# Kernel tuning notes

Hardware: AMD Instinct MI355X
Metric: run time of the kernel (lower is better)

Reference implementation:

```python
"""One inference step of a 1-layer hybrid streaming encoder (Griffin-style parallel branches).

Each layer: RMSNorm -> one combined input projection whose columns are split among
  (a) stick-breaking attention (8 heads x 64, no softmax, no positional encoding, strictly causal per frame)
  (b) short gated convolution mixer (512 channels: y = B * conv3(C * x_in), causal depthwise width 3)
  (c) two per-channel sigmoid branch gates (D_MODEL wide each);
each branch is projected to D_MODEL, merged by its gate, then one output projection; residual add;
RMSNorm -> squared-ReLU MLP (4*D_MODEL); residual add; per-layer input embedding p[i] projected to
D_MODEL and gated by sigmoid of a projection of the RMSNormed residual; residual add. Final RMSNorm.

Inputs:
  x_prompt (BATCH, SEQ, D_MODEL), x_sample (DEC_BATCH, DEC_SEQ, D_MODEL)
  p_prompt (DEPTH, BATCH, SEQ, 256), p_sample (DEPTH, DEC_BATCH, DEC_SEQ, 256)
  cache_k, cache_v (DEPTH, DEC_BATCH, PAST_LEN, N_HEADS, HEAD_DIM)  K/V rows of the cached frames
  cache_conv (DEPTH, DEC_BATCH, CONV_K-1, CONV_WIDTH)              last conv input rows
Output tuple:
  (y_prompt (BATCH, SEQ, D_MODEL),
   y_sample (DEC_BATCH, DEC_SEQ, D_MODEL),
   k_prompt (DEPTH, BATCH, SEQ, N_HEADS, HEAD_DIM), v_prompt (same),
   conv_prompt (DEPTH, BATCH, CONV_K-1, CONV_WIDTH),
   k_sample (DEPTH, DEC_BATCH, DEC_SEQ, N_HEADS, HEAD_DIM), v_sample (same),
   conv_sample (DEPTH, DEC_BATCH, CONV_K-1, CONV_WIDTH))
"""
import math
import jax, jax.numpy as jnp
from jax import lax
import numpy as np

D_MODEL = 1024
BATCH = 4
SEQ = 8192
DEPTH = 1
DEC_BATCH = 32
DEC_SEQ = 32
PAST_LEN = 2048

N_HEADS = 8
HEAD_DIM = 64
SB_WIDTH = N_HEADS * HEAD_DIM
CONV_WIDTH = 512
CONV_K = 3
PLE_DIM = 256
D_FF = 4 * D_MODEL
Q_BLOCK = 128
EPS = 1e-6
SPLITS = tuple(int(s) for s in np.cumsum([SB_WIDTH, SB_WIDTH, SB_WIDTH, CONV_WIDTH, CONV_WIDTH, CONV_WIDTH, D_MODEL]))
N_PROJ = 3 * SB_WIDTH + 3 * CONV_WIDTH + 2 * D_MODEL


def rmsnorm(x, g):
    xf = x.astype(jnp.float32)
    y = xf * lax.rsqrt(jnp.mean(xf * xf, axis=-1, keepdims=True) + EPS)
    return y.astype(x.dtype) * g


def stick_breaking(q, k, v, q_pos, k_pos):
    """q (B,Tq,H,D), k/v (B,Tk,H,D), q_pos (Tq,), k_pos (Tk,). Strictly causal (s < t).
    A[t,s] = beta[t,s] * prod_{s<j<t} (1 - beta[t,j]), in log space."""
    scale = 1.0 / math.sqrt(HEAD_DIM)
    z = jnp.einsum('bqhd,bkhd->bhqk', q.astype(jnp.float32), k.astype(jnp.float32)) * scale
    mask = k_pos[None, :] < q_pos[:, None]
    log_1m = jnp.where(mask, jax.nn.log_sigmoid(-z), 0.0)
    tail = lax.cumsum(log_1m, axis=3, reverse=True) - log_1m
    a = jnp.where(mask, jnp.exp(jax.nn.log_sigmoid(z) + tail), 0.0)
    out = jnp.einsum('bhqk,bkhd->bqhd', a, v.astype(jnp.float32))
    return out.astype(v.dtype)


def sb_prompt(q, k, v):
    """Sweep 128-query blocks over the whole prompt; keys are all prompt frames (masked)."""
    b, t, h, d = q.shape
    nb = t // Q_BLOCK
    qb = q.reshape(b, nb, Q_BLOCK, h, d).swapaxes(0, 1)
    pos = jnp.arange(t, dtype=jnp.int32).reshape(nb, Q_BLOCK)
    kpos = jnp.arange(t, dtype=jnp.int32)
    out = lax.map(lambda a: stick_breaking(a[0], k, v, a[1], kpos), (qb, pos))
    return out.swapaxes(0, 1).reshape(b, t, h, d)


def causal_conv(u, buf, w):
    """Depthwise causal conv of width CONV_K. u (B,T,C), buf (B,CONV_K-1,C), w (CONV_K,C)."""
    t = u.shape[1]
    up = jnp.concatenate([buf, u], axis=1)
    y = sum(w[j] * up[:, j:j + t] for j in range(CONV_K))
    return y, up[:, -(CONV_K - 1):]


def layer(x, p, attend, conv_buf, g_mix, w_in, conv_w, w_attn_out, w_conv_out, w_o,
          g_ffn, w_up, w_down, g_ple, w_ple_gate, w_ple):
    b, t, _ = x.shape
    h = rmsnorm(x, g_mix)
    proj = h @ w_in
    q, k, v, cb, cc, cx, ga, gc = jnp.split(proj, SPLITS, axis=-1)
    q = q.reshape(b, t, N_HEADS, HEAD_DIM)
    k = k.reshape(b, t, N_HEADS, HEAD_DIM)
    v = v.reshape(b, t, N_HEADS, HEAD_DIM)
    y_attn = attend(q, k, v).reshape(b, t, SB_WIDTH) @ w_attn_out
    conv_out, new_buf = causal_conv(cc * cx, conv_buf, conv_w)
    y_conv = (cb * conv_out) @ w_conv_out
    merged = jax.nn.sigmoid(ga) * y_attn + jax.nn.sigmoid(gc) * y_conv
    x = x + merged @ w_o
    f = jnp.square(jax.nn.relu(rmsnorm(x, g_ffn) @ w_up)) @ w_down
    x = x + f
    x = x + jax.nn.sigmoid(rmsnorm(x, g_ple) @ w_ple_gate) * (p @ w_ple)
    return x, k, v, new_buf


def setup_inputs(seed: int = 0) -> dict:
    key = jax.random.key(seed)
    ks = jax.random.split(key, 24)
    f32 = jnp.float32
    n = lambda k, shape, s: jax.random.normal(k, shape, f32) * s
    return {
        "x_prompt": n(ks[0], (BATCH, SEQ, D_MODEL), 1.0),
        "x_sample": n(ks[1], (DEC_BATCH, DEC_SEQ, D_MODEL), 1.0),
        "p_prompt": n(ks[2], (DEPTH, BATCH, SEQ, PLE_DIM), 1.0),
        "p_sample": n(ks[3], (DEPTH, DEC_BATCH, DEC_SEQ, PLE_DIM), 1.0),
        "cache_k": n(ks[4], (DEPTH, DEC_BATCH, PAST_LEN, N_HEADS, HEAD_DIM), 1.0),
        "cache_v": n(ks[5], (DEPTH, DEC_BATCH, PAST_LEN, N_HEADS, HEAD_DIM), 1.0),
        "cache_conv": n(ks[6], (DEPTH, DEC_BATCH, CONV_K - 1, CONV_WIDTH), 1.0),
        "g_mix": 1.0 + n(ks[7], (DEPTH, D_MODEL), 0.02),
        "w_in": n(ks[8], (DEPTH, D_MODEL, N_PROJ), D_MODEL ** -0.5),
        "conv_w": n(ks[9], (DEPTH, CONV_K, CONV_WIDTH), CONV_K ** -0.5),
        "w_attn_out": n(ks[10], (DEPTH, SB_WIDTH, D_MODEL), SB_WIDTH ** -0.5),
        "w_conv_out": n(ks[11], (DEPTH, CONV_WIDTH, D_MODEL), CONV_WIDTH ** -0.5),
        "w_o": n(ks[12], (DEPTH, D_MODEL, D_MODEL), D_MODEL ** -0.5),
        "g_ffn": 1.0 + n(ks[13], (DEPTH, D_MODEL), 0.02),
        "w_up": n(ks[14], (DEPTH, D_MODEL, D_FF), D_MODEL ** -0.5),
        "w_down": n(ks[15], (DEPTH, D_FF, D_MODEL), D_FF ** -0.5),
        "g_ple": 1.0 + n(ks[16], (DEPTH, D_MODEL), 0.02),
        "w_ple_gate": n(ks[17], (DEPTH, D_MODEL, D_MODEL), D_MODEL ** -0.5),
        "w_ple": n(ks[18], (DEPTH, PLE_DIM, D_MODEL), PLE_DIM ** -0.5),
        "g_final": 1.0 + n(ks[19], (D_MODEL,), 0.02),
    }


def reference(x_prompt, x_sample, p_prompt, p_sample, cache_k, cache_v, cache_conv,
              g_mix, w_in, conv_w, w_attn_out, w_conv_out, w_o,
              g_ffn, w_up, w_down, g_ple, w_ple_gate, w_ple, g_final):
    xp, xs = x_prompt, x_sample
    kp_l, vp_l, cp_l, ks_l, vs_l, cs_l = [], [], [], [], [], []
    for i in range(DEPTH):
        w = (g_mix[i], w_in[i], conv_w[i], w_attn_out[i], w_conv_out[i], w_o[i],
             g_ffn[i], w_up[i], w_down[i], g_ple[i], w_ple_gate[i], w_ple[i])
        buf0 = jnp.zeros((xp.shape[0], CONV_K - 1, CONV_WIDTH), xp.dtype)
        xp, kp, vp, cp = layer(xp, p_prompt[i], sb_prompt, buf0, *w)
        ck, cv = cache_k[i], cache_v[i]
        past = ck.shape[1]

        def sb_sample(q, k, v, ck=ck, cv=cv, past=past):
            t = q.shape[1]
            kk = jnp.concatenate([ck, k], axis=1)
            vv = jnp.concatenate([cv, v], axis=1)
            q_pos = past + jnp.arange(t, dtype=jnp.int32)
            k_pos = jnp.arange(past + t, dtype=jnp.int32)
            return stick_breaking(q, kk, vv, q_pos, k_pos)

        xs, ks_, vs_, cs = layer(xs, p_sample[i], sb_sample, cache_conv[i], *w)
        kp_l.append(kp); vp_l.append(vp); cp_l.append(cp)
        ks_l.append(ks_); vs_l.append(vs_); cs_l.append(cs)
    y_prompt = rmsnorm(xp, g_final)
    y_sample = rmsnorm(xs, g_final)
    return (y_prompt, y_sample,
            jnp.stack(kp_l), jnp.stack(vp_l), jnp.stack(cp_l),
            jnp.stack(ks_l), jnp.stack(vs_l), jnp.stack(cs_l))
```

## Files before the change

### kernel.hip

```cpp
#include <hip/hip_runtime.h>
#include <hip/hip_cooperative_groups.h>
#include <cstdio>
#include <cstdint>
namespace cg = cooperative_groups;

#define DI __device__ __forceinline__
typedef unsigned short bf16_t;
typedef short bf16x8 __attribute__((ext_vector_type(8)));
typedef float f32x4 __attribute__((ext_vector_type(4)));
typedef float f32x2 __attribute__((ext_vector_type(2)));
typedef float f32x16 __attribute__((ext_vector_type(16)));
typedef unsigned u32x4 __attribute__((ext_vector_type(4)));
typedef unsigned u32x2 __attribute__((ext_vector_type(2)));
typedef __bf16 bf16v2 __attribute__((ext_vector_type(2)));

constexpr int D = 1024, NPROJ = 5120, MP = 32768, MS = 1024, M = MP + MS, SEQ = 8192, DSEQ = 32, PAST = 2048;
constexpr int NH = 8, HD = 64, SBW = 512, CW = 512, PLE = 256, DFF = 4096, P4W = 4096;
constexpr float EPS = 1e-6f;
constexpr size_t O_Y = 0, O_KP = (size_t)M * D, O_VP = O_KP + (size_t)MP * SBW, O_CP = O_VP + (size_t)MP * SBW,
                 O_KS = O_CP + 4 * 2 * CW, O_VS = O_KS + (size_t)MS * SBW, O_CS = O_VS + (size_t)MS * SBW;
constexpr size_t W_IN = 0, W_AO = W_IN + (size_t)NPROJ * D * 2, W_CO = W_AO + (size_t)D * SBW * 2, W_O = W_CO + (size_t)D * CW * 2,
                 W_UP = W_O + (size_t)D * D * 2, W_DN = W_UP + (size_t)DFF * D * 2, W_PG = W_DN + (size_t)D * DFF * 2,
                 W_PL = W_PG + (size_t)D * D * 2, W_RS0 = W_PL + (size_t)D * PLE * 2, W_SS = W_RS0 + (size_t)M * 4,
                 W_PB = W_SS + (size_t)3 * M * 4, W_RA = W_PB + (size_t)M * PLE * 2, W_RB = W_RA + (size_t)M * D * 2,
                 W_RC = W_RB + (size_t)M * D * 2, W_BAR = W_RC + (size_t)M * P4W * 2, W_PE = W_BAR + 16384, W_END = W_PE + (size_t)M * D * 2;

struct Params {
  const float *x_p, *x_s, *p_p, *p_s, *cache_k, *cache_v, *cache_conv;
  const float *g_mix, *w_in, *conv_w, *w_ao, *w_co, *w_o, *g_ffn, *w_up, *w_dn, *g_ple, *w_pg, *w_pl, *g_final;
  float* out; unsigned char* ws;
};

extern __shared__ __attribute__((aligned(16))) unsigned char dyn_lds[];

DI unsigned pk2(float lo, float hi) { f32x2 f = {lo, hi}; bf16v2 b = __builtin_convertvector(f, bf16v2); return __builtin_bit_cast(unsigned, b); }
DI float bf2f(unsigned h16) { return __uint_as_float(h16 << 16); }
DI float bflo(unsigned u) { return __uint_as_float(u << 16); }
DI float bfhi(unsigned u) { return __uint_as_float(u & 0xffff0000u); }
DI bf16x8 cvt8(f32x4 a, f32x4 b) { u32x4 u = {pk2(a.x, a.y), pk2(a.z, a.w), pk2(b.x, b.y), pk2(b.z, b.w)}; return __builtin_bit_cast(bf16x8, u); }
DI float sigmoidf_(float v) { return 1.f / (1.f + __expf(-v)); }
DI float wave_sum(float v) {
#pragma unroll
  for (int o = 1; o < 64; o <<= 1) v += __shfl_xor(v, o);
  return v;
}

constexpr int BM = 256, BK = 64, HALF = 128, NXCD = 8, WGM = 8, HT = HALF * BK, SHM_B = 8 * HT * 2;
DI int lds_byte(int r, int c) { int st = (r >> 4) * 2 + (c >> 5), rr = r & 15, cc = c & 31, ob = rr * 64 + cc * 2; return st * 1024 + (ob ^ (((ob >> 9) & 1) << 5)); }
DI void stage_rc(int b, int& R, int& C) { int st = b / 1024, sb = b % 1024, swz = sb ^ (((sb >> 9) & 1) << 5); R = (st >> 1) * 16 + swz / 64; C = (st & 1) * 32 + (swz % 64) / 2; }

DI bool tile_order(int i, int G, int c, int nM, int nN, int& pm, int& pn) {
  const int nwg = nM * nN; const long L = (long)i * G + c; if (L >= nwg) return false;
  int wgid = (int)L; { const int q = nwg / NXCD, r = nwg % NXCD, xcd = wgid % NXCD, off = wgid / NXCD; wgid = (xcd < r ? xcd * (q + 1) : r * (q + 1) + (xcd - r) * q) + off; }
  const int nig = WGM * nN, gid = wgid / nig, fm = gid * WGM, gsz = (nM - fm) < WGM ? (nM - fm) : WGM;
  pm = fm + ((wgid % nig) % gsz); pn = (wgid % nig) / gsz; return true;
}

typedef f32x4 acc_t[2][2][4][2];
DI void gemm_kloop(const bf16_t* __restrict__ A, const bf16_t* __restrict__ Bt, const int K, const int brow, const int bcol, acc_t& acc) {
  bf16_t* shm = (bf16_t*)dyn_lds;
  int tid = threadIdx.x; asm volatile("" : "+v"(tid));
#define SA(b, h) (shm + ((b) * 2 + (h)) * HT)
#define SB(b, h) (shm + (4 + (b) * 2 + (h)) * HT)
#define STAGE(P, BASE, br, kt) do { const char* _ub = (const char*)(BASE) + ((size_t)(br) * K + (size_t)(kt) * BK) * 2; \
    __builtin_amdgcn_global_load_lds((const unsigned*)(_ub + voff0), (unsigned*)((char*)(P) + wbase), 16, 0, 0); \
    __builtin_amdgcn_global_load_lds((const unsigned*)(_ub + voff1), (unsigned*)((char*)(P) + wbase + 8192), 16, 0, 0); } while (0)
#define LDA(dst, b, h) for (int m = 0; m < 4; ++m) for (int k = 0; k < 2; ++k) \
    dst[m][k] = *reinterpret_cast<const bf16x8*>((char*)SA(b, h) + lds_byte(wr * 64 + m * 16 + fr, k * 32 + fq * 8))
#define LDB(dst, b, h) for (int n = 0; n < 2; ++n) for (int k = 0; k < 2; ++k) \
    dst[n][k] = *reinterpret_cast<const bf16x8*>((char*)SB(b, h) + lds_byte(wc * 32 + n * 16 + fr, k * 32 + fq * 8))
#define MMA(ai, bj, At_, Bt_) do { __builtin_amdgcn_s_setprio(1); \
    for (int m = 0; m < 4; ++m) for (int n = 0; n < 2; ++n) for (int k = 0; k < 2; ++k) \
      acc[ai][bj][m][n] = __builtin_amdgcn_mfma_f32_16x16x32_bf16(Bt_[n][k], At_[m][k], acc[ai][bj][m][n], 0, 0, 0); \
    __builtin_amdgcn_s_setprio(0); } while (0)
#define WAIT_V(n) asm volatile("s_waitcnt vmcnt(" #n ")" ::: "memory")
#define WAIT_L(n) asm volatile("s_waitcnt lgkmcnt(" #n ")" ::: "memory")
#define BAR __builtin_amdgcn_s_barrier()
#define SCHED __builtin_amdgcn_sched_barrier(0)
  const int wid = tid >> 6, lane = tid & 63, wr = wid >> 2, wc = wid & 3, fr = lane & 15, fq = lane >> 4;
  bf16x8 At[4][2], B0[2][2], B1[2][2];
  const int nt = K / BK;
  const int wbase = __builtin_amdgcn_readfirstlane((tid & ~63) * 16);
  unsigned voff0, voff1;
  { int r_, c_; stage_rc(tid * 16, r_, c_); voff0 = (unsigned)(r_ * K + c_) * 2u; stage_rc(tid * 16 + 8192, r_, c_); voff1 = (unsigned)(r_ * K + c_) * 2u; }
  STAGE(SB(0, 0), Bt, bcol, 0); STAGE(SA(0, 0), A, brow, 0);
  STAGE(SB(0, 1), Bt, bcol + HALF, 0); STAGE(SA(0, 1), A, brow + HALF, 0);
  if (wr == 1) BAR;
  WAIT_V(4); BAR;
  STAGE(SB(1, 0), Bt, bcol, 1); STAGE(SA(1, 0), A, brow, 1); STAGE(SB(1, 1), Bt, bcol + HALF, 1);
  WAIT_V(6); BAR;
  for (int t = 0; t < nt - 2; t += 2) {
    LDB(B0, 0, 0); SCHED; LDA(At, 0, 0); STAGE(SA(1, 1), A, brow + HALF, t + 1);
    WAIT_L(8); BAR; WAIT_L(0); MMA(0, 0, At, B0); BAR; SCHED;
    LDB(B1, 0, 1); STAGE(SB(0, 0), Bt, bcol, t + 2);
    BAR; WAIT_L(0); MMA(0, 1, At, B1); BAR;
    LDA(At, 0, 1); STAGE(SA(0, 0), A, brow, t + 2);
    BAR; WAIT_L(0); MMA(1, 0, At, B0); BAR; SCHED;
    STAGE(SB(0, 1), Bt, bcol + HALF, t + 2);
    WAIT_V(6); BAR; MMA(1, 1, At, B1); BAR;
    LDB(B0, 1, 0); SCHED; LDA(At, 1, 0); STAGE(SA(0, 1), A, brow + HALF, t + 2);
    WAIT_L(8); BAR; WAIT_L(0); MMA(0, 0, At, B0); BAR; SCHED;
    LDB(B1, 1, 1); STAGE(SB(1, 0), Bt, bcol, t + 3);
    BAR; WAIT_L(0); MMA(0, 1, At, B1); BAR;
    LDA(At, 1, 1); STAGE(SA(1, 0), A, brow, t + 3);
    BAR; WAIT_L(0); MMA(1, 0, At, B0); BAR; SCHED;
    STAGE(SB(1, 1), Bt, bcol + HALF, t + 3);
    WAIT_V(6); BAR; MMA(1, 1, At, B1); BAR;
  }
  { LDB(B0, 0, 0); LDA(At, 0, 0); STAGE(SA(1, 1), A, brow + HALF, nt - 1);
    BAR; WAIT_L(0); MMA(0, 0, At, B0); BAR;
    LDB(B1, 0, 1); BAR; WAIT_L(0); MMA(0, 1, At, B1); BAR;
    LDA(At, 0, 1); WAIT_V(4); BAR; WAIT_L(0); MMA(1, 0, At, B0); MMA(1, 1, At, B1); BAR; }
  { LDB(B0, 1, 0); LDA(At, 1, 0); WAIT_V(2); BAR; WAIT_L(0); MMA(0, 0, At, B0); BAR;
    LDB(B1, 1, 1); WAIT_V(0); BAR; WAIT_L(0); MMA(0, 1, At, B1); BAR;
    LDA(At, 1, 1); BAR; WAIT_L(0); MMA(1, 0, At, B0); MMA(1, 1, At, B1); BAR; }
  if (wr == 0) BAR;
}
template <class F>
DI void epi_call(acc_t& acc, const int brow, const int bcol, const F& f) {
  int tid2 = threadIdx.x, brow2 = brow, bcol2 = bcol;
  asm volatile("" : "+v"(tid2), "+s"(brow2), "+s"(bcol2));
  const int wid2 = tid2 >> 6, lane2 = tid2 & 63;
  f(acc, brow2, bcol2, wid2 >> 2, wid2 & 3, lane2 & 15, lane2 >> 4);
}
template <class Epi>
DI void gemm_tile(const bf16_t* __restrict__ A, const bf16_t* __restrict__ Bt, const int K, const int brow, const int bcol, const Epi& epi) {
  acc_t acc = {};
  gemm_kloop(A, Bt, K, brow, bcol, acc);
  epi_call(acc, brow, bcol, epi);
}

template <class Epi>
DI void gemm_phase(const bf16_t* A, const bf16_t* Bt, int Mrows, int N, int K, const Epi& epi) {
  const int nM = Mrows / BM, nN = N / BM;
  for (int i = 0;; ++i) {
    int pm, pn; if (!tile_order(i, gridDim.x, blockIdx.x, nM, nN, pm, pn)) break;
    gemm_tile(A, Bt, K, pm * BM, pn * BM, epi);
  }
}

DI void st_bf16x4(bf16_t* p, f32x4 v) { u32x2 u = {pk2(v.x, v.y), pk2(v.z, v.w)}; *(u32x2*)p = u; }
DI f32x4 ld_bf16x4(const bf16_t* p) { u32x2 u = *(const u32x2*)p; f32x4 v = {bflo(u.x), bfhi(u.x), bflo(u.y), bfhi(u.y)}; return v; }

#define EPI_ROWS for (int ai = 0; ai < 2; ++ai) for (int m = 0; m < 4; ++m)
#define EPI_COLS for (int bj = 0; bj < 2; ++bj) for (int n = 0; n < 2; ++n)
#define EPI_BJ for (int bj = 0; bj < 2; ++bj)
#define EPI_ROW (brow + ai * HALF + wr * 64 + m * 16 + fr)
#define EPI_COL (bcol + bj * HALF + wc * 32 + n * 16 + fq * 4)
#define EPI_COL8 (bcol + bj * HALF + wc * 32 + fq * 8)
DI void st_bf16x8(bf16_t* p, f32x4 a, f32x4 b) { u32x4 u = {pk2(a.x, a.y), pk2(a.z, a.w), pk2(b.x, b.y), pk2(b.z, b.w)}; *(u32x4*)p = u; }
DI void unpack8(const u32x4 u, f32x4& a, f32x4& b) { a = (f32x4){bflo(u.x), bfhi(u.x), bflo(u.y), bfhi(u.y)}; b = (f32x4){bflo(u.z), bfhi(u.z), bflo(u.w), bfhi(u.w)}; }

struct EpiIn {
  const float* rs0; bf16_t* proj4; float* out;
  DI void operator()(const acc_t& acc, int brow, int bcol, int wr, int wc, int fr, int fq) const {
    float rr[2][4];
#pragma unroll
    EPI_ROWS rr[ai][m] = rs0[EPI_ROW];
    if (bcol >= 512 && bcol < 1536) {
#pragma unroll
      EPI_ROWS { const int row = EPI_ROW; const float r = rr[ai][m];
#pragma unroll
        EPI_COLS { const int col = EPI_COL; f32x4 v = acc[ai][bj][m][n] * r;
          const int isv = bcol >= 1024; const int c = col - (isv ? 1024 : 512);
          float* dst = (row < MP) ? out + (isv ? O_VP : O_KP) + (size_t)row * SBW + c : out + (isv ? O_VS : O_KS) + (size_t)(row - MP) * SBW + c;
          *(f32x4*)dst = v; } }
    } else if (bcol < 2048) {
      const float sc = (bcol < 512) ? 0.18033688011112042f   : 1.f; const int sh = (bcol < 512) ? 0 : 1024;
#pragma unroll
      EPI_ROWS { const int row = EPI_ROW; const float r = rr[ai][m] * sc;
#pragma unroll
        EPI_BJ { st_bf16x8(proj4 + (size_t)row * P4W + (EPI_COL8 - sh), acc[ai][bj][m][0] * r, acc[ai][bj][m][1] * r); } }
    } else {
      const bool gate = bcol >= 3072; const int t = ((bcol - (gate ? 3072 : 2048)) >> 8) * 128;
#pragma unroll
      EPI_ROWS { const int row = EPI_ROW; const float r = rr[ai][m]; const int ch = t + wc * 32 + fq * 8;
        const f32x4 a0 = acc[ai][0][m][0] * r, a1 = acc[ai][0][m][1] * r, b0 = acc[ai][1][m][0] * r, b1 = acc[ai][1][m][1] * r;
        if (!gate) { st_bf16x8(proj4 + (size_t)row * P4W + 1024 + ch, a0 * b0, a1 * b1); }
        else { f32x4 rho0, rho1, sg0, sg1;
#pragma unroll
          for (int e = 0; e < 4; ++e) {
            { const float ea = __expf(-a0[e]), eb = __expf(-fmaxf(b0[e], -80.f)); sg0[e] = 1.f / (1.f + eb); rho0[e] = (1.f + eb) / (1.f + ea); }
            { const float ea = __expf(-a1[e]), eb = __expf(-fmaxf(b1[e], -80.f)); sg1[e] = 1.f / (1.f + eb); rho1[e] = (1.f + eb) / (1.f + ea); } }
          st_bf16x8(proj4 + (size_t)row * P4W + 2048 + ch, rho0, rho1); st_bf16x8(proj4 + (size_t)row * P4W + 3072 + ch, sg0, sg1); } }
    }
  }
};
template <bool FINAL>
struct EpiGate {
  const bf16_t* proj4; int off; bf16_t* merged;
  DI void operator()(acc_t& acc, int brow, int bcol, int wr, int wc, int fr, int fq) const {
    u32x4 g[2][4][2];
#pragma unroll
    EPI_ROWS { const int row = EPI_ROW;
#pragma unroll
      EPI_BJ g[ai][m][bj] = *(const u32x4*)(proj4 + (size_t)row * P4W + off + EPI_COL8); }
#pragma unroll
    EPI_ROWS { const int row = EPI_ROW;
#pragma unroll
      EPI_BJ { f32x4 g0, g1; unpack8(g[ai][m][bj], g0, g1);
        if (FINAL) st_bf16x8(merged + (size_t)row * D + EPI_COL8, acc[ai][bj][m][0] * g0, acc[ai][bj][m][1] * g1);
        else { acc[ai][bj][m][0] *= g0; acc[ai][bj][m][1] *= g1; } } }
  }
};
template <int MODE>
struct EpiRes {
  const float *x_p, *x_s; const bf16_t* resb; bf16_t* outb; float* ss; const float* ssprev; const bf16_t* pe;
  DI void operator()(const acc_t& acc, int brow, int bcol, int wr, int wc, int fr, int fq) const {
#pragma unroll
    for (int ai = 0; ai < 2; ++ai) {
      f32x4 resf[4][2][2]; u32x4 resh[4][2], peh[4][2]; float rr[4];
#pragma unroll
      for (int m = 0; m < 4; ++m) { const int row = EPI_ROW;
        if (MODE == 2) rr[m] = ssprev[row];
#pragma unroll
        EPI_BJ { const int col = EPI_COL8;
          if (MODE == 0) { const float* xp = (row < MP) ? x_p + (size_t)row * D + col : x_s + (size_t)(row - MP) * D + col;
            resf[m][bj][0] = *(const f32x4*)xp; resf[m][bj][1] = *(const f32x4*)(xp + 4); }
          else resh[m][bj] = *(const u32x4*)(resb + (size_t)row * D + col);
          if (MODE == 2) peh[m][bj] = *(const u32x4*)(pe + (size_t)row * D + col); } }
#pragma unroll
      for (int m = 0; m < 4; ++m) { const int row = EPI_ROW; float part = 0.f; float r = 0.f;
        if (MODE == 2) r = rsqrtf(rr[m] * (1.f / D) + EPS);
#pragma unroll
        EPI_BJ { const int col = EPI_COL8; f32x4 a0 = acc[ai][bj][m][0], a1 = acc[ai][bj][m][1]; f32x4 r0, r1;
          if (MODE == 0) { r0 = resf[m][bj][0]; r1 = resf[m][bj][1]; } else unpack8(resh[m][bj], r0, r1);
          if (MODE == 2) { f32x4 e0, e1; unpack8(peh[m][bj], e0, e1); a0 = a0 * r; a1 = a1 * r;
            const f32x4 s0 = {sigmoidf_(a0.x), sigmoidf_(a0.y), sigmoidf_(a0.z), sigmoidf_(a0.w)}, s1 = {sigmoidf_(a1.x), sigmoidf_(a1.y), sigmoidf_(a1.z), sigmoidf_(a1.w)};
            a0 = s0 * e0; a1 = s1 * e1; }
          const f32x4 o0 = r0 + a0, o1 = r1 + a1;
          st_bf16x8(outb + (size_t)row * D + col, o0, o1);
          part += (o0.x * o0.x + o0.y * o0.y + o0.z * o0.z + o0.w * o0.w) + (o1.x * o1.x + o1.y * o1.y + o1.z * o1.z + o1.w * o1.w); }
        part += __shfl_xor(part, 16); part += __shfl_xor(part, 32);
        if (fq == 0) atomicAdd(ss + row, part); }
    }
  }
};
struct EpiUp {
  const float* ss1; bf16_t* u;
  DI void operator()(const acc_t& acc, int brow, int bcol, int wr, int wc, int fr, int fq) const {
    float rr[2][4];
#pragma unroll
    EPI_ROWS rr[ai][m] = ss1[EPI_ROW];
#pragma unroll
    EPI_ROWS { const int row = EPI_ROW; const float r = rsqrtf(rr[ai][m] * (1.f / D) + EPS);
#pragma unroll
      EPI_BJ { f32x4 a0 = acc[ai][bj][m][0] * r, a1 = acc[ai][bj][m][1] * r;
        const f32x4 z0 = {fmaxf(a0.x, 0.f), fmaxf(a0.y, 0.f), fmaxf(a0.z, 0.f), fmaxf(a0.w, 0.f)}, z1 = {fmaxf(a1.x, 0.f), fmaxf(a1.y, 0.f), fmaxf(a1.z, 0.f), fmaxf(a1.w, 0.f)};
        st_bf16x8(u + (size_t)row * DFF + EPI_COL8, z0 * z0, z1 * z1); } }
  }
};
struct EpiPe {
  bf16_t* pe;
  DI void operator()(const acc_t& acc, int brow, int bcol, int wr, int wc, int fr, int fq) const {
#pragma unroll
    EPI_ROWS { const int row = EPI_ROW;
#pragma unroll
      EPI_BJ { st_bf16x8(pe + (size_t)row * D + EPI_COL8, acc[ai][bj][m][0], acc[ai][bj][m][1]); } }
  }
};

DI int win_perm(int n) {
  if (n < 2048) return n;
  if (n < 3072) { const int r = n - 2048, c = r & 511; return 2048 + 256 * (c >> 7) + ((r >> 9) ? 128 : 0) + (c & 127); }
  const int r = n - 3072, c = r & 1023; return 3072 + 256 * (c >> 7) + ((r >> 10) ? 128 : 0) + (c & 127);
}
template <bool PERM>
DI void transpose_item(const float* __restrict__ W, const float* __restrict__ g, int K, int N, bf16_t* __restrict__ WT, float* scr, int item, int lane) {
  const int nblk = N / 32, kb = item / nblk, nb = item % nblk, k0 = 64 * kb, n0 = 32 * nb;
  const int n0d = PERM ? win_perm(n0) : n0;
  const bool p32 = !(PERM && n0 >= 512 && n0 < 1536);
  float wv[32];
#pragma unroll
  for (int i = 0; i < 32; ++i) { const int kk = 2 * i + (lane >> 5); wv[i] = W[(size_t)(k0 + kk) * N + n0 + (lane & 31)]; }
  if (g) {
#pragma unroll
    for (int i = 0; i < 32; ++i) wv[i] *= g[k0 + 2 * i + (lane >> 5)]; }
#pragma unroll
  for (int i = 0; i < 32; ++i) scr[(2 * i + (lane >> 5)) * 33 + (lane & 31)] = wv[i];
  asm volatile("s_waitcnt lgkmcnt(0)" ::: "memory");
  const int c = lane & 7;
#pragma unroll
  for (int j = 0; j < 4; ++j) { const int n = (lane >> 3) + 8 * j; const int ns = p32 ? (8 * ((n & 15) >> 2) + 4 * (n >> 4) + (n & 3)) : n; const float* s = scr + (8 * c) * 33 + ns;
    u32x4 o = {pk2(s[0 * 33], s[1 * 33]), pk2(s[2 * 33], s[3 * 33]), pk2(s[4 * 33], s[5 * 33]), pk2(s[6 * 33], s[7 * 33])};
    *(u32x4*)(WT + (size_t)(n0d + n) * K + k0 + 8 * c) = o; }
  asm volatile("s_waitcnt lgkmcnt(0)" ::: "memory");
}

#define MFMA32(a, b, c) __builtin_amdgcn_mfma_f32_32x32x16_bf16((a), (b), (c), 0, 0, 0)
DI void attn_load(const float* __restrict__ Kp, const float* __restrict__ Vp, int i, int half, f32x4 (&kr)[8], float (&vr)[32]) {
#pragma unroll
  for (int s = 0; s < 4; ++s) { const f32x4* kp = (const f32x4*)(Kp + (size_t)i * SBW + 16 * s + 8 * half); kr[2 * s] = kp[0]; kr[2 * s + 1] = kp[1]; }
#pragma unroll
  for (int s = 0; s < 2; ++s)
#pragma unroll
    for (int jj = 0; jj < 8; ++jj) { const int key = 16 * s + 8 * (jj >> 2) + 4 * half + (jj & 3);
      vr[(2 * s) * 8 + jj] = Vp[(size_t)key * SBW + i]; vr[(2 * s + 1) * 8 + jj] = Vp[(size_t)key * SBW + 32 + i]; }
}
template <bool DIAG>
DI void attn_weights(const f32x16& sacc, int i, int half, float& C, float (&a)[16]) {
  float be[16], om[16];
#pragma unroll
  for (int r = 0; r < 16; ++r) { const float z = sacc[r];
    const float e = __builtin_amdgcn_exp2f(-fabsf(z)), rc = __builtin_amdgcn_rcpf(1.f + e), er = e * rc;
    float b = (z >= 0.f) ? rc : er, o = (z >= 0.f) ? er : rc;
    if (DIAG) { const int key = (r & 3) + 8 * (r >> 2) + 4 * half; const bool valid = key < i; b = valid ? b : 0.f; o = valid ? o : 1.f; }
    be[r] = b; om[r] = o; }
  float G[4], Pn[4];
#pragma unroll
  for (int g = 0; g < 4; ++g) { G[g] = (om[4 * g] * om[4 * g + 1]) * (om[4 * g + 2] * om[4 * g + 3]); Pn[g] = __shfl_xor(G[g], 32); }
  float run = C;
#pragma unroll
  for (int g = 3; g >= 0; --g) { float t = half ? run : run * Pn[g];
#pragma unroll
    for (int u = 3; u >= 0; --u) { a[4 * g + u] = be[4 * g + u] * t; t *= om[4 * g + u]; }
    run *= G[g] * Pn[g]; }
  C = run;
}
DI void attn_task(const Params& p, const int qb, const int h, int lane) {
  const bf16_t* proj4 = (const bf16_t*)(p.ws + W_RC);
  bf16_t* attn = (bf16_t*)(p.ws + W_RB);
  const int i = lane & 31, half = lane >> 5;
  int qtok0, nblk; const float *k0p, *v0p, *k1p, *v1p;
  if (qb < MP / 32) { const int b = qb >> 8, t0 = (qb & 255) * 32; qtok0 = b * SEQ + t0; nblk = (t0 >> 5) + 1;
    k0p = p.out + O_KP + (size_t)qtok0 * SBW; v0p = p.out + O_VP + (size_t)qtok0 * SBW; k1p = k0p; v1p = v0p; }
  else { const int b = qb - MP / 32; qtok0 = MP + b * DSEQ; nblk = 1 + PAST / 32;
    k0p = p.out + O_KS + (size_t)(b * DSEQ) * SBW; v0p = p.out + O_VS + (size_t)(b * DSEQ) * SBW;
    k1p = p.cache_k + (size_t)(b * PAST + PAST) * SBW; v1p = p.cache_v + (size_t)(b * PAST + PAST) * SBW; }
  k0p += h * HD; v0p += h * HD; k1p += h * HD; v1p += h * HD;
  bf16x8 qf[4];
  { const bf16_t* qp = proj4 + (size_t)(qtok0 + i) * P4W + h * HD + 8 * half;
#pragma unroll
    for (int s = 0; s < 4; ++s) qf[s] = *(const bf16x8*)(qp + 16 * s); }
  f32x16 o0 = {}, o1 = {};
  float C = 1.f;
  f32x4 kr[8]; float vr[32];
  bf16x8 kf[4], vf[4];
#define ATTN_CVT() do { _Pragma("unroll") for (int s = 0; s < 4; ++s) kf[s] = cvt8(kr[2 * s], kr[2 * s + 1]); \
    _Pragma("unroll") for (int q = 0; q < 4; ++q) { u32x4 v = {pk2(vr[8 * q], vr[8 * q + 1]), pk2(vr[8 * q + 2], vr[8 * q + 3]), pk2(vr[8 * q + 4], vr[8 * q + 5]), pk2(vr[8 * q + 6], vr[8 * q + 7])}; \
      vf[q] = __builtin_bit_cast(bf16x8, v); } } while (0)
  attn_load(k0p, v0p, i, half, kr, vr);
  ATTN_CVT();
  for (int it = 0; it < nblk; ++it) {
    { const int itn = (it + 1 < nblk) ? it + 1 : it;
      attn_load(k1p - (size_t)itn * 32 * SBW, v1p - (size_t)itn * 32 * SBW, i, half, kr, vr); }
    __builtin_amdgcn_sched_barrier(0);
    f32x16 sacc = {};
#pragma unroll
    for (int s = 0; s < 4; ++s) sacc = MFMA32(kf[s], qf[s], sacc);
    float a[16];
    if (it == 0) attn_weights<true>(sacc, i, half, C, a); else attn_weights<false>(sacc, i, half, C, a);
#pragma unroll
    for (int s = 0; s < 2; ++s) {
      u32x4 pu = {pk2(a[8 * s], a[8 * s + 1]), pk2(a[8 * s + 2], a[8 * s + 3]), pk2(a[8 * s + 4], a[8 * s + 5]), pk2(a[8 * s + 6], a[8 * s + 7])};
      const bf16x8 pf = __builtin_bit_cast(bf16x8, pu);
      o0 = MFMA32(vf[2 * s], pf, o0);
      o1 = MFMA32(vf[2 * s + 1], pf, o1); }
    if (__all(C == 0.f)) break;
    __builtin_amdgcn_sched_barrier(0);
    ATTN_CVT();
  }
  bf16_t* op = attn + (size_t)(qtok0 + i) * SBW + h * HD + 4 * half;
#pragma unroll
  for (int g = 0; g < 4; ++g) {
    f32x4 a0 = {o0[4 * g], o0[4 * g + 1], o0[4 * g + 2], o0[4 * g + 3]}; st_bf16x4(op + 8 * g, a0);
    f32x4 a1 = {o1[4 * g], o1[4 * g + 1], o1[4 * g + 2], o1[4 * g + 3]}; st_bf16x4(op + 32 + 8 * g, a1); }
}

DI void conv_items(const Params& p) {
  const bf16_t* proj4 = (const bf16_t*)(p.ws + W_RC);
  bf16_t* convg = (bf16_t*)(p.ws + W_RB) + (size_t)M * SBW;
  const int total = (M / 8) * (CW / 8);
  for (int idx = blockIdx.x * blockDim.x + threadIdx.x; idx < total; idx += gridDim.x * blockDim.x) {
    const int tok0 = (idx >> 6) * 8, c0 = (idx & 63) * 8;
    int b, t0, T; const float* buf; float* nb;
    if (tok0 < MP) { b = tok0 >> 13; t0 = tok0 & (SEQ - 1); T = SEQ; buf = nullptr; nb = p.out + O_CP + (size_t)b * 2 * CW; }
    else { const int s = tok0 - MP; b = s >> 5; t0 = s & (DSEQ - 1); T = DSEQ; buf = p.cache_conv + (size_t)b * 2 * CW; nb = p.out + O_CS + (size_t)b * 2 * CW; }
    const bf16_t* row = proj4 + (size_t)tok0 * P4W + c0;
    u32x4 ur[10], cr[8];
#pragma unroll
    for (int j = 0; j < 8; ++j) { ur[j + 2] = *(const u32x4*)(row + (size_t)j * P4W + 1024); cr[j] = *(const u32x4*)(row + (size_t)j * P4W + 512); }
    float w0[8], w1[8], w2[8];
#pragma unroll
    for (int e = 0; e < 8; ++e) { w0[e] = p.conv_w[c0 + e]; w1[e] = p.conv_w[CW + c0 + e]; w2[e] = p.conv_w[2 * CW + c0 + e]; }
    float um2[8], um1[8];
    if (t0 > 0) { const u32x4 x2 = *(const u32x4*)(row - 2 * (size_t)P4W + 1024), x1 = *(const u32x4*)(row - (size_t)P4W + 1024);
#pragma unroll
      for (int e = 0; e < 4; ++e) { um2[2 * e] = bflo(x2[e]); um2[2 * e + 1] = bfhi(x2[e]); um1[2 * e] = bflo(x1[e]); um1[2 * e + 1] = bfhi(x1[e]); } }
    else {
#pragma unroll
      for (int e = 0; e < 8; ++e) { um2[e] = buf ? buf[c0 + e] : 0.f; um1[e] = buf ? buf[CW + c0 + e] : 0.f; } }
#pragma unroll
    for (int j = 0; j < 8; ++j) {
      float u0[8], cbv[8], o[8];
#pragma unroll
      for (int e = 0; e < 4; ++e) { u0[2 * e] = bflo(ur[j + 2][e]); u0[2 * e + 1] = bfhi(ur[j + 2][e]); cbv[2 * e] = bflo(cr[j][e]); cbv[2 * e + 1] = bfhi(cr[j][e]); }
#pragma unroll
      for (int e = 0; e < 8; ++e) o[e] = cbv[e] * (w0[e] * um2[e] + w1[e] * um1[e] + w2[e] * u0[e]);
      u32x4 ov = {pk2(o[0], o[1]), pk2(o[2], o[3]), pk2(o[4], o[5]), pk2(o[6], o[7])};
      *(u32x4*)(convg + (size_t)(tok0 + j) * CW + c0) = ov;
      if (t0 + j >= T - 2) { float* d = nb + (size_t)(t0 + j - (T - 2)) * CW + c0;
#pragma unroll
        for (int e = 0; e < 8; ++e) d[e] = u0[e]; }
#pragma unroll
      for (int e = 0; e < 8; ++e) { um2[e] = um1[e]; um1[e] = u0[e]; }
    }
  }
}

#define XB_TMO      128
#define XB_XCNT(j)  (256  + 64 * (j))
#define XB_XSUB(j)  (1280 + 64 * (j))
#define XB_XGEN(j)  (2304 + 64 * (j))
#define XB_TOP      3328
#define XB_TOPGEN   3392
#define XCD_BAR_WORDS 3456
#define XB_SPIN_CAP (1u << 18)
#define LAS __attribute__((address_space(3)))
DI unsigned xb_ld(unsigned* p) { return __hip_atomic_load(p, __ATOMIC_RELAXED, __HIP_MEMORY_SCOPE_AGENT); }
DI unsigned xb_add(unsigned* p, unsigned v) { return __hip_atomic_fetch_add(p, v, __ATOMIC_RELAXED, __HIP_MEMORY_SCOPE_AGENT); }
DI unsigned xb_xcc_id() { return (unsigned)__builtin_amdgcn_s_getreg((3 << 11) | 20) & 0xFu; }
#define XB_SPIN(cond, bar) do { unsigned _sp = 0; while (cond) { __builtin_amdgcn_s_sleep(1); \
    if ((++_sp & 255u) == 0u) { if (xb_ld(&(bar)[XB_TMO])) break; if (_sp > XB_SPIN_CAP) { atomicAdd(&(bar)[XB_TMO], 1u); break; } } } } while (0)
struct XcdBarrier { unsigned* bar; unsigned x; volatile LAS unsigned* st; };
DI XcdBarrier xcd_barrier_post(unsigned* bar, volatile LAS unsigned* st) {
  XcdBarrier b; b.bar = bar; b.x = xb_xcc_id(); b.st = st;
  if (threadIdx.x == 0) (void)xb_add(&bar[XB_XCNT(b.x)], 1u);
  return b;
}
DI void xcd_barrier_complete(unsigned* bar, unsigned x, unsigned& nloc, unsigned& nx) {
  const unsigned G = gridDim.x * gridDim.y * gridDim.z;
  unsigned sum, cnt, mine, sp = 0u;
  for (;;) {
    sum = 0u; cnt = 0u; mine = 0u;
#pragma unroll
    for (unsigned j = 0; j < 16; ++j) { const unsigned c = xb_ld(&bar[XB_XCNT(j)]); sum += c; cnt += (c > 0u) ? 1u : 0u; mine = (j == x) ? c : mine; }
    if (sum == G) break;
    __builtin_amdgcn_s_sleep(1);
    if ((++sp & 255u) == 0u) { if (xb_ld(&bar[XB_TMO])) break; if (sp > XB_SPIN_CAP) { atomicAdd(&bar[XB_TMO], 1u); break; } }
  }
  nloc = mine > 0u ? mine : 1u; nx = cnt > 0u ? cnt : 1u;
}
DI void xcd_barrier(const XcdBarrier& b) {
  asm volatile("s_waitcnt vmcnt(0)" ::: "memory");
  __syncthreads();
  if (threadIdx.x == 0) {
    unsigned* bar = b.bar;
    __builtin_amdgcn_s_waitcnt(0);
    unsigned nloc = b.st[0], nx = b.st[1];
    if (nloc == 0u) { xcd_barrier_complete(bar, b.x, nloc, nx); b.st[0] = nloc; b.st[1] = nx; }
    const unsigned old = xb_add(&bar[XB_XSUB(b.x)], 1u);
    const unsigned gen = old / nloc;
    if (old + 1u == (gen + 1u) * nloc) {
      __builtin_amdgcn_fence(__ATOMIC_RELEASE, "agent");
      asm volatile("s_waitcnt vmcnt(0)" ::: "memory");
      const unsigned og = xb_add(&bar[XB_TOP], 1u);
      const unsigned tg = og / nx;
      if (og + 1u == (tg + 1u) * nx) xb_add(&bar[XB_TOPGEN], 1u);
      else XB_SPIN(xb_ld(&bar[XB_TOPGEN]) == tg, bar);
      __builtin_amdgcn_fence(__ATOMIC_ACQUIRE, "agent");
      xb_add(&bar[XB_XGEN(b.x)], 1u);
      asm volatile("s_waitcnt vmcnt(0)" ::: "memory");
    } else {
      XB_SPIN(xb_ld(&bar[XB_XGEN(b.x)]) == gen, bar);
      __builtin_amdgcn_fence(__ATOMIC_ACQUIRE, "agent");
      asm volatile("s_waitcnt vmcnt(0)" ::: "memory");
    }
  }
  __syncthreads();
}

__global__ void __launch_bounds__(512, 2) fwd_megakernel(Params p) {
  cg::grid_group grid = cg::this_grid();
  const int lane = threadIdx.x & 63, wave = threadIdx.x >> 6;
  const int gw = blockIdx.x * 8 + wave, NGW = gridDim.x * 8;
  const int gtid = blockIdx.x * blockDim.x + threadIdx.x, NT = gridDim.x * blockDim.x;
  unsigned char* ws = p.ws;
  bf16_t *wInT = (bf16_t*)(ws + W_IN), *wAoT = (bf16_t*)(ws + W_AO), *wCoT = (bf16_t*)(ws + W_CO), *wOT = (bf16_t*)(ws + W_O),
         *wUpT = (bf16_t*)(ws + W_UP), *wDnT = (bf16_t*)(ws + W_DN), *wPgT = (bf16_t*)(ws + W_PG), *wPlT = (bf16_t*)(ws + W_PL);
  float* rs0 = (float*)(ws + W_RS0); float* ss = (float*)(ws + W_SS);
  bf16_t* PE = (bf16_t*)(ws + W_PE);
  bf16_t *pb = (bf16_t*)(ws + W_PB), *RA = (bf16_t*)(ws + W_RA), *RB = (bf16_t*)(ws + W_RB), *RC = (bf16_t*)(ws + W_RC);
  float* y = p.out + O_Y;
  __shared__ uint4 xb_words;
  if (threadIdx.x == 0) xb_words = make_uint4(0u, 0u, 0u, 0u);
  __syncthreads();
  const XcdBarrier xb = xcd_barrier_post((unsigned*)(ws + W_BAR), (volatile LAS unsigned*)&xb_words);

  {
    float* scr = (float*)dyn_lds + wave * (64 * 33);
    constexpr int I0 = (D / 64) * (NPROJ / 32), I1 = (SBW / 64) * (D / 32), I2 = I1, I3 = (D / 64) * (D / 32), I4 = (D / 64) * (DFF / 32),
                  I5 = (DFF / 64) * (D / 32), I6 = I3, I7 = (PLE / 64) * (D / 32), NI = I0 + I1 + I2 + I3 + I4 + I5 + I6 + I7;
    for (int it = gw; it < NI; it += NGW) {
      int r = it;
      if (r < I0) { transpose_item<true>(p.w_in, p.g_mix, D, NPROJ, wInT, scr, r, lane); continue; } r -= I0;
      if (r < I1) { transpose_item<false>(p.w_ao, nullptr, SBW, D, wAoT, scr, r, lane); continue; } r -= I1;
      if (r < I2) { transpose_item<false>(p.w_co, nullptr, CW, D, wCoT, scr, r, lane); continue; } r -= I2;
      if (r < I3) { transpose_item<false>(p.w_o, nullptr, D, D, wOT, scr, r, lane); continue; } r -= I3;
      if (r < I4) { transpose_item<false>(p.w_up, p.g_ffn, D, DFF, wUpT, scr, r, lane); continue; } r -= I4;
      if (r < I5) { transpose_item<false>(p.w_dn, nullptr, DFF, D, wDnT, scr, r, lane); continue; } r -= I5;
      if (r < I6) { transpose_item<false>(p.w_pg, p.g_ple, D, D, wPgT, scr, r, lane); continue; } r -= I6;
      transpose_item<false>(p.w_pl, nullptr, PLE, D, wPlT, scr, r, lane);
    }
    for (int row0 = gw * 4; row0 < M; row0 += NGW * 4) {
      f32x4 v[4][4];
#pragma unroll
      for (int q = 0; q < 4; ++q) { const int row = row0 + q;
        const float* xr = (row < MP) ? p.x_p + (size_t)row * D : p.x_s + (size_t)(row - MP) * D;
        const f32x4* x4 = (const f32x4*)xr + lane;
#pragma unroll
        for (int j = 0; j < 4; ++j) v[q][j] = x4[64 * j]; }
#pragma unroll
      for (int q = 0; q < 4; ++q) { const int row = row0 + q; float sq = 0.f;
#pragma unroll
        for (int j = 0; j < 4; ++j) sq += (v[q][j].x * v[q][j].x + v[q][j].y * v[q][j].y) + (v[q][j].z * v[q][j].z + v[q][j].w * v[q][j].w);
        sq = wave_sum(sq);
        if (lane == 0) rs0[row] = rsqrtf(sq * (1.f / D) + EPS);
        u32x2* o8 = (u32x2*)(RA + (size_t)row * D) + lane;
#pragma unroll
        for (int j = 0; j < 4; ++j) { u32x2 o = {pk2(v[q][j].x, v[q][j].y), pk2(v[q][j].z, v[q][j].w)}; o8[64 * j] = o; } }
    }
    for (int idx0 = gtid; idx0 < M * PLE / 4; idx0 += NT * 4) {
      f32x4 v[4];
#pragma unroll
      for (int q = 0; q < 4; ++q) { const int idx = idx0 + q * NT; if (idx < M * PLE / 4) { const size_t e = (size_t)idx * 4;
          v[q] = *(const f32x4*)((e < (size_t)MP * PLE) ? p.p_p + e : p.p_s + (e - (size_t)MP * PLE)); } }
#pragma unroll
      for (int q = 0; q < 4; ++q) { const int idx = idx0 + q * NT; if (idx < M * PLE / 4) st_bf16x4(pb + (size_t)idx * 4, v[q]); }
    }
    for (int idx = gtid; idx < 3 * M; idx += NT) ss[idx] = 0.f;
  }
  if (p.ws == nullptr) grid.sync();
  xcd_barrier(xb);
  { EpiIn e{rs0, RC, p.out}; gemm_phase(RA, wInT, M, NPROJ, D, e); }
  { const int G = gridDim.x, ntl = (M / BM) * (NPROJ / BM), rem = ntl % G, c = blockIdx.x;
    const int nidle = (rem == 0) ? G : G - rem, q = (rem == 0) ? c : c - rem;
    if (q >= 0) { EpiPe e{PE};
      for (int t = q; t < (M / BM) * (D / BM); t += nidle) gemm_tile(pb, wPlT, PLE, (t >> 2) * BM, (t & 3) * BM, e); } }
  xcd_barrier(xb);
  { constexpr int NU = (MP / 32 / 8) * NH;
    const int upb = (NU + gridDim.x - 1) / gridDim.x;
    for (int j = 0; j < upb; ++j) { const int u = blockIdx.x * upb + j; if (u >= NU) break;
      const int bh = u >> 5, g = u & 31; attn_task(p, (bh >> 3) * (SEQ / 32) + g * 8 + wave, bh & 7, lane); }
    for (int sb = 0; sb < MS / DSEQ; ++sb) if ((sb * 8 + (sb & 7)) % gridDim.x == blockIdx.x) attn_task(p, MP / 32 + sb, wave, lane); }
  conv_items(p);
  xcd_barrier(xb);
  {
    const int nM = M / BM, nN = D / BM;
    for (int i = 0;; ++i) { int pm, pn; if (!tile_order(i, gridDim.x, blockIdx.x, nM, nN, pm, pn)) break;
      acc_t acc = {};
      gemm_kloop(RB, wAoT, SBW, pm * BM, pn * BM, acc);
      { EpiGate<false> e{RC, 2048, nullptr}; epi_call(acc, pm * BM, pn * BM, e); }
      gemm_kloop(RB + (size_t)M * SBW, wCoT, CW, pm * BM, pn * BM, acc);
      { EpiGate<true> e{RC, 3072, RA}; epi_call(acc, pm * BM, pn * BM, e); } }
  }
  xcd_barrier(xb);
  { EpiRes<0> e{p.x_p, p.x_s, nullptr, RB, ss, nullptr, nullptr}; gemm_phase(RA, wOT, M, D, D, e); }
  xcd_barrier(xb);
  { EpiUp e{ss, RC}; gemm_phase(RB, wUpT, M, DFF, D, e); }
  xcd_barrier(xb);
  { EpiRes<1> e{nullptr, nullptr, RB, RA, ss + M, nullptr, nullptr}; gemm_phase(RC, wDnT, M, D, DFF, e); }
  xcd_barrier(xb);
  { EpiRes<2> e{nullptr, nullptr, RA, RC, ss + 2 * M, ss + M, PE}; gemm_phase(RA, wPgT, M, D, D, e); }
  xcd_barrier(xb);
  for (int idx0 = gtid; idx0 < M * (D / 8); idx0 += NT * 4) {
    u32x4 xv[4]; float rv[4];
#pragma unroll
    for (int q = 0; q < 4; ++q) { const int idx = idx0 + q * NT; if (idx < M * (D / 8)) { const int row = idx >> 7, c = (idx & 127) * 8;
        xv[q] = *(const u32x4*)(RC + (size_t)row * D + c); rv[q] = ss[2 * M + row]; } }
#pragma unroll
    for (int q = 0; q < 4; ++q) { const int idx = idx0 + q * NT; if (idx < M * (D / 8)) { const int row = idx >> 7, c = (idx & 127) * 8;
        const float r = rsqrtf(rv[q] * (1.f / D) + EPS); f32x4 a0, a1; unpack8(xv[q], a0, a1);
        const f32x4 g0 = *(const f32x4*)(p.g_final + c), g1 = *(const f32x4*)(p.g_final + c + 4);
        *(f32x4*)(y + (size_t)row * D + c) = a0 * r * g0; *(f32x4*)(y + (size_t)row * D + c + 4) = a1 * r * g1; } }
  }
}

extern "C" void kernel_launch(void* const* d_in, const int* in_sizes, int n_in, void* d_out, int out_size, void* d_ws, size_t ws_size, hipStream_t stream) {
  static int grid_blocks = 0;
  if (grid_blocks == 0) {
    if (ws_size < W_END) { fprintf(stderr, "kernel_launch: workspace too small (%zu < %zu)\n", ws_size, (size_t)W_END); grid_blocks = -1; return; }
    int dev = 0, cus = 0, per_cu = 0;
    hipGetDevice(&dev);
    hipDeviceGetAttribute(&cus, hipDeviceAttributeMultiprocessorCount, dev);
    hipFuncSetAttribute((const void*)fwd_megakernel, hipFuncAttributeMaxDynamicSharedMemorySize, SHM_B);
    hipOccupancyMaxActiveBlocksPerMultiprocessor(&per_cu, (const void*)fwd_megakernel, 512, SHM_B);
    if (per_cu < 1) { fprintf(stderr, "kernel_launch: occupancy query says %d blocks/CU\n", per_cu); per_cu = 1; }
    grid_blocks = cus;
  }
  if (grid_blocks < 0) return;
  Params p{};
  p.x_p = (const float*)d_in[0]; p.x_s = (const float*)d_in[1]; p.p_p = (const float*)d_in[2]; p.p_s = (const float*)d_in[3];
  p.cache_k = (const float*)d_in[4]; p.cache_v = (const float*)d_in[5]; p.cache_conv = (const float*)d_in[6];
  p.g_mix = (const float*)d_in[7]; p.w_in = (const float*)d_in[8]; p.conv_w = (const float*)d_in[9]; p.w_ao = (const float*)d_in[10];
  p.w_co = (const float*)d_in[11]; p.w_o = (const float*)d_in[12]; p.g_ffn = (const float*)d_in[13]; p.w_up = (const float*)d_in[14];
  p.w_dn = (const float*)d_in[15]; p.g_ple = (const float*)d_in[16]; p.w_pg = (const float*)d_in[17]; p.w_pl = (const float*)d_in[18];
  p.g_final = (const float*)d_in[19];
  p.out = (float*)d_out; p.ws = (unsigned char*)d_ws;
  (void)hipMemsetAsync((unsigned char*)d_ws + W_BAR, 0, XCD_BAR_WORDS * 4, stream);
  void* args[] = {&p};
  hipError_t e = hipLaunchCooperativeKernel((const void*)fwd_megakernel, dim3(grid_blocks), dim3(512), args, SHM_B, stream);
  if (e != hipSuccess) fprintf(stderr, "cooperative launch failed: %s (grid %d)\n", hipGetErrorString(e), grid_blocks);
}
```

Baseline: 1.586 ms.

## Defer weight transposes into tail-idle blocks and split-K the decode down-projection

Moves the transposes of w_o, w_up, w_down and w_ple_gate out of the startup phase. Blocks that would sit idle in the tail wave of earlier GEMM phases now do them. The down-projection for the 1024 decode rows is split four ways along K into fp32 partial buffers, followed by a separate reduction pass that adds the residual and computes the squared norms. The goal is to fill tail-wave bubbles and cut startup latency. In exchange it adds one extra grid barrier, extra fp32 partial traffic, and reuses the PB workspace region for the partials.

```diff
diff --git a/kernel.hip b/kernel.hip
--- a/kernel.hip
+++ b/kernel.hip
@@ -57,12 +57,12 @@
 }
 
 typedef f32x4 acc_t[2][2][4][2];
-DI void gemm_kloop(const bf16_t* __restrict__ A, const bf16_t* __restrict__ Bt, const int K, const int brow, const int bcol, acc_t& acc) {
+DI void gemm_kloop(const bf16_t* __restrict__ A, const bf16_t* __restrict__ Bt, const int K, const int brow, const int bcol, acc_t& acc, const int ld) {
   bf16_t* shm = (bf16_t*)dyn_lds;
   int tid = threadIdx.x; asm volatile("" : "+v"(tid));
 #define SA(b, h) (shm + ((b) * 2 + (h)) * HT)
 #define SB(b, h) (shm + (4 + (b) * 2 + (h)) * HT)
-#define STAGE(P, BASE, br, kt) do { const char* _ub = (const char*)(BASE) + ((size_t)(br) * K + (size_t)(kt) * BK) * 2; \
+#define STAGE(P, BASE, br, kt) do { const char* _ub = (const char*)(BASE) + ((size_t)(br) * ld + (size_t)(kt) * BK) * 2; \
     __builtin_amdgcn_global_load_lds((const unsigned*)(_ub + voff0), (unsigned*)((char*)(P) + wbase), 16, 0, 0); \
     __builtin_amdgcn_global_load_lds((const unsigned*)(_ub + voff1), (unsigned*)((char*)(P) + wbase + 8192), 16, 0, 0); } while (0)
 #define LDA(dst, b, h) for (int m = 0; m < 4; ++m) for (int k = 0; k < 2; ++k) \
@@ -82,7 +82,7 @@
   const int nt = K / BK;
   const int wbase = __builtin_amdgcn_readfirstlane((tid & ~63) * 16);
   unsigned voff0, voff1;
-  { int r_, c_; stage_rc(tid * 16, r_, c_); voff0 = (unsigned)(r_ * K + c_) * 2u; stage_rc(tid * 16 + 8192, r_, c_); voff1 = (unsigned)(r_ * K + c_) * 2u; }
+  { int r_, c_; stage_rc(tid * 16, r_, c_); voff0 = (unsigned)(r_ * ld + c_) * 2u; stage_rc(tid * 16 + 8192, r_, c_); voff1 = (unsigned)(r_ * ld + c_) * 2u; }
   STAGE(SB(0, 0), Bt, bcol, 0); STAGE(SA(0, 0), A, brow, 0);
   STAGE(SB(0, 1), Bt, bcol + HALF, 0); STAGE(SA(0, 1), A, brow + HALF, 0);
   if (wr == 1) BAR;
@@ -126,7 +126,7 @@
 template <class Epi>
 DI void gemm_tile(const bf16_t* __restrict__ A, const bf16_t* __restrict__ Bt, const int K, const int brow, const int bcol, const Epi& epi) {
   acc_t acc = {};
-  gemm_kloop(A, Bt, K, brow, bcol, acc);
+  gemm_kloop(A, Bt, K, brow, bcol, acc, K);
   epi_call(acc, brow, bcol, epi);
 }
 
@@ -248,6 +248,15 @@
       EPI_BJ { f32x4 a0 = acc[ai][bj][m][0] * r, a1 = acc[ai][bj][m][1] * r;
         const f32x4 z0 = {fmaxf(a0.x, 0.f), fmaxf(a0.y, 0.f), fmaxf(a0.z, 0.f), fmaxf(a0.w, 0.f)}, z1 = {fmaxf(a1.x, 0.f), fmaxf(a1.y, 0.f), fmaxf(a1.z, 0.f), fmaxf(a1.w, 0.f)};
         st_bf16x8(u + (size_t)row * DFF + EPI_COL8, z0 * z0, z1 * z1); } }
+  }
+};
+struct EpiPartial {
+  float* part;
+  DI void operator()(const acc_t& acc, int brow, int bcol, int wr, int wc, int fr, int fq) const {
+#pragma unroll
+    EPI_ROWS { const int row = EPI_ROW;
+#pragma unroll
+      EPI_BJ { float* d = part + (size_t)row * D + EPI_COL8; *(f32x4*)d = acc[ai][bj][m][0]; *(f32x4*)(d + 4) = acc[ai][bj][m][1]; } }
   }
 };
 struct EpiPe {
@@ -472,9 +481,8 @@
 
 __global__ void __launch_bounds__(512, 2) fwd_megakernel(Params p) {
   cg::grid_group grid = cg::this_grid();
-  const int lane = threadIdx.x & 63, wave = threadIdx.x >> 6;
-  const int gw = blockIdx.x * 8 + wave, NGW = gridDim.x * 8;
-  const int gtid = blockIdx.x * blockDim.x + threadIdx.x, NT = gridDim.x * blockDim.x;
+  const int NGW = gridDim.x * 8, NT = gridDim.x * blockDim.x;
+#define PHASE_IDS int tid_ = threadIdx.x; asm volatile("" : "+v"(tid_)); const int lane = tid_ & 63, wave = tid_ >> 6, gw = blockIdx.x * 8 + wave, gtid = blockIdx.x * 512 + tid_; (void)lane; (void)wave; (void)gw; (void)gtid;
   unsigned char* ws = p.ws;
   bf16_t *wInT = (bf16_t*)(ws + W_IN), *wAoT = (bf16_t*)(ws + W_AO), *wCoT = (bf16_t*)(ws + W_CO), *wOT = (bf16_t*)(ws + W_O),
          *wUpT = (bf16_t*)(ws + W_UP), *wDnT = (bf16_t*)(ws + W_DN), *wPgT = (bf16_t*)(ws + W_PG), *wPlT = (bf16_t*)(ws + W_PL);
@@ -482,24 +490,21 @@
   bf16_t* PE = (bf16_t*)(ws + W_PE);
   bf16_t *pb = (bf16_t*)(ws + W_PB), *RA = (bf16_t*)(ws + W_RA), *RB = (bf16_t*)(ws + W_RB), *RC = (bf16_t*)(ws + W_RC);
   float* y = p.out + O_Y;
+  constexpr int I0 = (D / 64) * (NPROJ / 32), I1 = (SBW / 64) * (D / 32), I2 = I1, I3 = (D / 64) * (D / 32), I4 = (D / 64) * (DFF / 32),
+                  I5 = (DFF / 64) * (D / 32), I6 = I3, I7 = (PLE / 64) * (D / 32), NI = I0 + I1 + I2 + I3 + I4 + I5 + I6 + I7;
   __shared__ uint4 xb_words;
   if (threadIdx.x == 0) xb_words = make_uint4(0u, 0u, 0u, 0u);
   __syncthreads();
   const XcdBarrier xb = xcd_barrier_post((unsigned*)(ws + W_BAR), (volatile LAS unsigned*)&xb_words);
 
   {
+    PHASE_IDS
     float* scr = (float*)dyn_lds + wave * (64 * 33);
-    constexpr int I0 = (D / 64) * (NPROJ / 32), I1 = (SBW / 64) * (D / 32), I2 = I1, I3 = (D / 64) * (D / 32), I4 = (D / 64) * (DFF / 32),
-                  I5 = (DFF / 64) * (D / 32), I6 = I3, I7 = (PLE / 64) * (D / 32), NI = I0 + I1 + I2 + I3 + I4 + I5 + I6 + I7;
-    for (int it = gw; it < NI; it += NGW) {
+    for (int it = gw; it < I0 + I1 + I2 + I7; it += NGW) {
       int r = it;
       if (r < I0) { transpose_item<true>(p.w_in, p.g_mix, D, NPROJ, wInT, scr, r, lane); continue; } r -= I0;
       if (r < I1) { transpose_item<false>(p.w_ao, nullptr, SBW, D, wAoT, scr, r, lane); continue; } r -= I1;
       if (r < I2) { transpose_item<false>(p.w_co, nullptr, CW, D, wCoT, scr, r, lane); continue; } r -= I2;
-      if (r < I3) { transpose_item<false>(p.w_o, nullptr, D, D, wOT, scr, r, lane); continue; } r -= I3;
-      if (r < I4) { transpose_item<false>(p.w_up, p.g_ffn, D, DFF, wUpT, scr, r, lane); continue; } r -= I4;
-      if (r < I5) { transpose_item<false>(p.w_dn, nullptr, DFF, D, wDnT, scr, r, lane); continue; } r -= I5;
-      if (r < I6) { transpose_item<false>(p.w_pg, p.g_ple, D, D, wPgT, scr, r, lane); continue; } r -= I6;
       transpose_item<false>(p.w_pl, nullptr, PLE, D, wPlT, scr, r, lane);
     }
     for (int row0 = gw * 4; row0 < M; row0 += NGW * 4) {
@@ -538,7 +543,8 @@
     if (q >= 0) { EpiPe e{PE};
       for (int t = q; t < (M / BM) * (D / BM); t += nidle) gemm_tile(pb, wPlT, PLE, (t >> 2) * BM, (t & 3) * BM, e); } }
   xcd_barrier(xb);
-  { constexpr int NU = (MP / 32 / 8) * NH;
+  { PHASE_IDS
+    constexpr int NU = (MP / 32 / 8) * NH;
     const int upb = (NU + gridDim.x - 1) / gridDim.x;
     for (int j = 0; j < upb; ++j) { const int u = blockIdx.x * upb + j; if (u >= NU) break;
       const int bh = u >> 5, g = u & 31; attn_task(p, (bh >> 3) * (SEQ / 32) + g * 8 + wave, bh & 7, lane); }
@@ -549,20 +555,50 @@
     const int nM = M / BM, nN = D / BM;
     for (int i = 0;; ++i) { int pm, pn; if (!tile_order(i, gridDim.x, blockIdx.x, nM, nN, pm, pn)) break;
       acc_t acc = {};
-      gemm_kloop(RB, wAoT, SBW, pm * BM, pn * BM, acc);
+      gemm_kloop(RB, wAoT, SBW, pm * BM, pn * BM, acc, SBW);
       { EpiGate<false> e{RC, 2048, nullptr}; epi_call(acc, pm * BM, pn * BM, e); }
-      gemm_kloop(RB + (size_t)M * SBW, wCoT, CW, pm * BM, pn * BM, acc);
+      gemm_kloop(RB + (size_t)M * SBW, wCoT, CW, pm * BM, pn * BM, acc, CW);
       { EpiGate<true> e{RC, 3072, RA}; epi_call(acc, pm * BM, pn * BM, e); } }
+    { const int G = gridDim.x, rem = (nM * nN) % G, c = blockIdx.x; const int nidle = (rem == 0) ? G : G - rem, q = (rem == 0) ? c : c - rem;
+      if (q >= 0) { PHASE_IDS
+        float* scr = (float*)dyn_lds + wave * (64 * 33);
+        for (int it = q * 8 + wave; it < I3 + I4; it += nidle * 8) {
+          if (it < I3) transpose_item<false>(p.w_o, nullptr, D, D, wOT, scr, it, lane);
+          else transpose_item<false>(p.w_up, p.g_ffn, D, DFF, wUpT, scr, it - I3, lane); } } }
   }
   xcd_barrier(xb);
   { EpiRes<0> e{p.x_p, p.x_s, nullptr, RB, ss, nullptr, nullptr}; gemm_phase(RA, wOT, M, D, D, e); }
   xcd_barrier(xb);
   { EpiUp e{ss, RC}; gemm_phase(RB, wUpT, M, DFF, D, e); }
-  xcd_barrier(xb);
-  { EpiRes<1> e{nullptr, nullptr, RB, RA, ss + M, nullptr, nullptr}; gemm_phase(RC, wDnT, M, D, DFF, e); }
+  { const int G = gridDim.x, rem = ((M / BM) * (DFF / BM)) % G, c = blockIdx.x; const int nidle = (rem == 0) ? G : G - rem, q = (rem == 0) ? c : c - rem;
+    if (q >= 0) { PHASE_IDS
+      float* scr = (float*)dyn_lds + wave * (64 * 33);
+      for (int it = q * 8 + wave; it < I5 + I6; it += nidle * 8) {
+        if (it < I5) transpose_item<false>(p.w_dn, nullptr, DFF, D, wDnT, scr, it, lane);
+        else transpose_item<false>(p.w_pg, p.g_ple, D, D, wPgT, scr, it - I5, lane); } } }
+  xcd_barrier(xb);
+  { EpiRes<1> e{nullptr, nullptr, RB, RA, ss + M, nullptr, nullptr}; gemm_phase(RC, wDnT, MP, D, DFF, e); }
+  { float* part = (float*)(ws + W_PB);
+    for (int j = blockIdx.x; j < (MS / BM) * (D / BM) * 4; j += gridDim.x) { const int pm = j >> 4, pn = (j >> 2) & 3, kq = j & 3;
+      acc_t acc = {};
+      gemm_kloop(RC + (size_t)MP * DFF + kq * (DFF / 4), wDnT + kq * (DFF / 4), DFF / 4, pm * BM, pn * BM, acc, DFF);
+      EpiPartial e{part + (size_t)kq * MS * D}; epi_call(acc, pm * BM, pn * BM, e); } }
+  xcd_barrier(xb);
+  { PHASE_IDS
+    const float* part = (const float*)(ws + W_PB);
+    for (int r = gw; r < MS; r += NGW) { const int row = MP + r; float sq = 0.f;
+#pragma unroll
+      for (int j = 0; j < 4; ++j) { const int col = j * 256 + lane * 4;
+        f32x4 v = ld_bf16x4(RB + (size_t)row * D + col);
+#pragma unroll
+        for (int kq = 0; kq < 4; ++kq) v += *(const f32x4*)(part + ((size_t)kq * MS + r) * D + col);
+        st_bf16x4(RA + (size_t)row * D + col, v); sq += (v.x * v.x + v.y * v.y) + (v.z * v.z + v.w * v.w); }
+      sq = wave_sum(sq);
+      if (lane == 0) ss[M + row] = sq; } }
   xcd_barrier(xb);
   { EpiRes<2> e{nullptr, nullptr, RA, RC, ss + 2 * M, ss + M, PE}; gemm_phase(RA, wPgT, M, D, D, e); }
   xcd_barrier(xb);
+  { PHASE_IDS
   for (int idx0 = gtid; idx0 < M * (D / 8); idx0 += NT * 4) {
     u32x4 xv[4]; float rv[4];
 #pragma unroll
@@ -573,7 +609,7 @@
         const float r = rsqrtf(rv[q] * (1.f / D) + EPS); f32x4 a0, a1; unpack8(xv[q], a0, a1);
         const f32x4 g0 = *(const f32x4*)(p.g_final + c), g1 = *(const f32x4*)(p.g_final + c + 4);
         *(f32x4*)(y + (size_t)row * D + c) = a0 * r * g0; *(f32x4*)(y + (size_t)row * D + c + 4) = a1 * r * g1; } }
-  }
+  } }
 }
 
 extern "C" void kernel_launch(void* const* d_in, const int* in_sizes, int n_in, void* d_out, int out_size, void* d_ws, size_t ws_size, hipStream_t stream) {
```

New measurement: 1.520 ms. 4.1% less time.
